# Optimization experiments

Measured on AMD Instinct MI355X. Metric: run time of the kernel, lower is better.

Reference implementation:

```python
"""One inference step (1 layer) of a hybrid decoder: parallel HGRN2 + sliding-window GQA-with-sinks branches merged by learned sigmoid gates, then a squared-ReLU MLP.

Inputs:
  x_prompt     (BATCH, SEQ, D_MODEL)          new prompt sequences, positions 0..SEQ-1
  x_sample     (DEC_BATCH, DEC_SEQ, D_MODEL)  new tokens at positions PAST_LEN..PAST_LEN+DEC_SEQ-1
  cache_swa_k  (DEPTH, DEC_BATCH, WB, N_KV, HEAD_DIM)   rotary-applied keys of the last WB=min(WINDOW,PAST_LEN) positions
  cache_swa_v  (DEPTH, DEC_BATCH, WB, N_KV, HEAD_DIM)   values of the last WB positions
  state_hgrn   (DEPTH, DEC_BATCH, HG_HEADS, HG_DK, HG_DV) HGRN2 recurrent matrix state after PAST_LEN tokens
  weights (leading DEPTH axis except hgrn_lb_logits (DEPTH+1, ...) and normf_w (D_MODEL,))
Outputs (tuple):
  y_prompt       (BATCH, SEQ, D_MODEL)
  y_sample       (DEC_BATCH, DEC_SEQ, D_MODEL)
  new_k_prompt   (DEPTH, BATCH, WINDOW, N_KV, HEAD_DIM)   window buffer left by the prompt
  new_v_prompt   (DEPTH, BATCH, WINDOW, N_KV, HEAD_DIM)
  new_s_prompt   (DEPTH, BATCH, HG_HEADS, HG_DK, HG_DV)
  new_k_sample   (DEPTH, DEC_BATCH, WB, N_KV, HEAD_DIM)   updated window buffer
  new_v_sample   (DEPTH, DEC_BATCH, WB, N_KV, HEAD_DIM)
  new_s_sample   (DEPTH, DEC_BATCH, HG_HEADS, HG_DK, HG_DV)
"""
import math
import jax, jax.numpy as jnp
from jax import lax
import numpy as np

D_MODEL = 1024
BATCH = 4
SEQ = 4096
DEPTH = 1
DEC_BATCH = 128
DEC_SEQ = 4
PAST_LEN = 16384

HG_HEADS = 4
HG_DK = 128
HG_DV = 128
HG_FWIDTH = HG_HEADS * HG_DK
HG_WIDTH = HG_HEADS * HG_DV
HG_CHUNK = 64
N_Q = 8
N_KV = 2
HEAD_DIM = 64
GROUP = N_Q // N_KV
WINDOW = 128
ROT_DIM = HEAD_DIM // 4
ROPE_THETA = 500000.0
SWA_WIDTH = N_Q * HEAD_DIM
D_FF = 4 * D_MODEL
EPS = 1e-6
NEG_INF = -1e30
IN_SPLITS = (HG_FWIDTH, HG_FWIDTH, HG_WIDTH, HG_WIDTH, SWA_WIDTH, N_KV * HEAD_DIM, N_KV * HEAD_DIM, D_MODEL, D_MODEL)
D_IN = sum(IN_SPLITS)


def _rmsnorm(x, w):
    xf = x.astype(jnp.float32)
    y = xf * lax.rsqrt(jnp.mean(xf * xf, axis=-1, keepdims=True) + EPS)
    return (y * w.astype(jnp.float32)).astype(x.dtype)


def _rotary(x, pos):
    half = ROT_DIM // 2
    inv = jnp.exp(-math.log(ROPE_THETA) * jnp.arange(half, dtype=jnp.float32) * (2.0 / ROT_DIM))
    ang = pos.astype(jnp.float32)[:, None] * inv[None, :]
    cos = jnp.cos(ang)[:, None, :].astype(x.dtype)
    sin = jnp.sin(ang)[:, None, :].astype(x.dtype)
    x1 = x[..., :half]
    x2 = x[..., half:ROT_DIM]
    return jnp.concatenate([x1 * cos - x2 * sin, x2 * cos + x1 * sin, x[..., ROT_DIM:]], axis=-1)


def _hgrn_recurrence(q, logf, k, v, s0, chunk):
    B, H, T, _ = q.shape
    n = T // chunk
    def blocks(t):
        return t.reshape(B, H, n, chunk, t.shape[-1]).transpose(2, 0, 1, 3, 4)
    causal = jnp.tril(jnp.ones((chunk, chunk), dtype=bool))[:, :, None]
    def step(S, inp):
        qc, lc, kc, vc = inp
        b = jnp.cumsum(lc, axis=-2)
        o_inter = jnp.einsum('bhcd,bhde->bhce', qc * jnp.exp(b), S)
        diff = b[..., :, None, :] - b[..., None, :, :]
        decay = jnp.exp(jnp.where(causal, diff, -jnp.inf))
        attn = jnp.einsum('bhtd,bhtsd,bhsd->bhts', qc, decay, kc)
        o_intra = jnp.einsum('bhts,bhse->bhte', attn, vc)
        bl = b[..., -1:, :]
        S_new = jnp.exp(bl[..., 0, :])[..., None] * S + jnp.einsum('bhsd,bhse->bhde', kc * jnp.exp(bl - b), vc)
        return S_new, o_inter + o_intra
    S, o = lax.scan(step, s0.astype(jnp.float32), (blocks(q), blocks(logf), blocks(k), blocks(v)))
    o = o.transpose(1, 2, 0, 3, 4).reshape(B, H, T, v.shape[-1])
    return o, S


def _sink_attention(q, k, v, mask, sinks):
    s = jnp.einsum('...qhgd,...khd->...hgqk', q.astype(jnp.float32), k.astype(jnp.float32)) * (HEAD_DIM ** -0.5)
    s = jnp.where(mask, s, NEG_INF)
    sink = jnp.broadcast_to(sinks.astype(jnp.float32).reshape(N_KV, GROUP, 1, 1), s.shape[:-1] + (1,))
    p = jax.nn.softmax(jnp.concatenate([s, sink], axis=-1), axis=-1)[..., :-1]
    return jnp.einsum('...hgqk,...khd->...qhgd', p.astype(v.dtype), v)


def _swa_prompt(q, k, v, sinks):
    B, T = q.shape[:2]
    nb = T // WINDOW
    qb = q.reshape(B, nb, WINDOW, N_KV, GROUP, HEAD_DIM)
    kb = k.reshape(B, nb, WINDOW, N_KV, HEAD_DIM)
    vb = v.reshape(B, nb, WINDOW, N_KV, HEAD_DIM)
    padw = ((0, 0), (1, 0), (0, 0), (0, 0), (0, 0))
    k2 = jnp.concatenate([jnp.pad(kb, padw)[:, :-1], kb], axis=2)
    v2 = jnp.concatenate([jnp.pad(vb, padw)[:, :-1], vb], axis=2)
    i = jnp.arange(WINDOW)[:, None]
    j = jnp.arange(2 * WINDOW)[None, :]
    rel = i + WINDOW - j
    kpos = (jnp.arange(nb)[:, None, None] - 1) * WINDOW + j[None]
    mask = (rel >= 0)[None] & (rel < WINDOW)[None] & (kpos >= 0)
    o = _sink_attention(qb, k2, v2, mask[:, None, None], sinks)
    return o.reshape(B, T, SWA_WIDTH)


def _swa_sample(q, k, v, ck, cv, sinks):
    Bd, Tn = q.shape[:2]
    wb = ck.shape[1]
    kall = jnp.concatenate([ck, k], axis=1)
    vall = jnp.concatenate([cv, v], axis=1)
    qpos = PAST_LEN + jnp.arange(Tn)
    kpos = PAST_LEN - wb + jnp.arange(wb + Tn)
    rel = qpos[:, None] - kpos[None, :]
    mask = (rel >= 0) & (rel < WINDOW)
    o = _sink_attention(q.reshape(Bd, Tn, N_KV, GROUP, HEAD_DIM), kall, vall, mask, sinks)
    return o.reshape(Bd, Tn, SWA_WIDTH), kall[:, -wb:], vall[:, -wb:]


def _layer(x, pos, ck, cv, s0, w_in, lb, hg_norm_w, sinks, w_up_a, w_up_b, w_o, n1, n2, w_ff1, w_ff2):
    B, T, _ = x.shape
    h = _rmsnorm(x, n1)
    z = h @ w_in
    hq, hf, hi, hg, sq, sk, sv, ga, gb = jnp.split(z, np.cumsum(IN_SPLITS)[:-1], axis=-1)
    f = lb + (1.0 - lb) * jax.nn.sigmoid(hf.astype(jnp.float32))
    def heads(t, d):
        return t.reshape(B, T, HG_HEADS, d).transpose(0, 2, 1, 3)
    o_hg, s_new = _hgrn_recurrence(heads(hq.astype(jnp.float32), HG_DK), heads(jnp.log(f), HG_DK),
                                   heads(1.0 - f, HG_DK), heads(hi.astype(jnp.float32), HG_DV),
                                   s0, math.gcd(T, HG_CHUNK))
    o_hg = _rmsnorm(o_hg.transpose(0, 2, 1, 3), hg_norm_w)
    y_a = (o_hg.reshape(B, T, HG_WIDTH).astype(x.dtype) * jax.nn.silu(hg)) @ w_up_a
    q = _rotary(sq.reshape(B, T, N_Q, HEAD_DIM), pos)
    k = _rotary(sk.reshape(B, T, N_KV, HEAD_DIM), pos)
    v = sv.reshape(B, T, N_KV, HEAD_DIM)
    if ck is None:
        o_b = _swa_prompt(q, k, v, sinks)
        nk, nv = k[:, -WINDOW:], v[:, -WINDOW:]
    else:
        o_b, nk, nv = _swa_sample(q, k, v, ck, cv, sinks)
    y_b = o_b @ w_up_b
    m = jax.nn.sigmoid(ga) * y_a + jax.nn.sigmoid(gb) * y_b
    x = x + m @ w_o
    h2 = _rmsnorm(x, n2)
    x = x + jnp.square(jax.nn.relu(h2 @ w_ff1)) @ w_ff2
    return x, nk, nv, s_new.astype(x.dtype)


def setup_inputs(seed: int = 0) -> dict:
    key = jax.random.key(seed)
    ks = jax.random.split(key, 18)
    f32 = jnp.float32
    wb = min(WINDOW, PAST_LEN)
    nrm = lambda k, s, sc: jax.random.normal(k, s, f32) * sc
    return {
        "x_prompt": nrm(ks[0], (BATCH, SEQ, D_MODEL), 1.0),
        "x_sample": nrm(ks[1], (DEC_BATCH, DEC_SEQ, D_MODEL), 1.0),
        "cache_swa_k": nrm(ks[2], (DEPTH, DEC_BATCH, wb, N_KV, HEAD_DIM), 1.0),
        "cache_swa_v": nrm(ks[3], (DEPTH, DEC_BATCH, wb, N_KV, HEAD_DIM), 1.0),
        "state_hgrn": nrm(ks[4], (DEPTH, DEC_BATCH, HG_HEADS, HG_DK, HG_DV), 0.3),
        "w_in": nrm(ks[5], (DEPTH, D_MODEL, D_IN), D_MODEL ** -0.5),
        "hgrn_lb_logits": nrm(ks[6], (DEPTH + 1, HG_FWIDTH), 0.5),
        "hgrn_norm_w": 1.0 + nrm(ks[7], (DEPTH, HG_HEADS, HG_DV), 0.02),
        "sinks": nrm(ks[8], (DEPTH, N_Q), 1.0),
        "w_up_a": nrm(ks[9], (DEPTH, HG_WIDTH, D_MODEL), HG_WIDTH ** -0.5),
        "w_up_b": nrm(ks[10], (DEPTH, SWA_WIDTH, D_MODEL), SWA_WIDTH ** -0.5),
        "w_o": nrm(ks[11], (DEPTH, D_MODEL, D_MODEL), D_MODEL ** -0.5),
        "norm1_w": 1.0 + nrm(ks[12], (DEPTH, D_MODEL), 0.02),
        "norm2_w": 1.0 + nrm(ks[13], (DEPTH, D_MODEL), 0.02),
        "w_ff1": nrm(ks[14], (DEPTH, D_MODEL, D_FF), D_MODEL ** -0.5),
        "w_ff2": nrm(ks[15], (DEPTH, D_FF, D_MODEL), D_FF ** -0.5),
        "normf_w": 1.0 + nrm(ks[16], (D_MODEL,), 0.02),
    }


def reference(x_prompt, x_sample, cache_swa_k, cache_swa_v, state_hgrn, w_in, hgrn_lb_logits, hgrn_norm_w,
              sinks, w_up_a, w_up_b, w_o, norm1_w, norm2_w, w_ff1, w_ff2, normf_w):
    lb_all = jnp.cumsum(jax.nn.softmax(hgrn_lb_logits.astype(jnp.float32), axis=0), axis=0)
    bp, tp = x_prompt.shape[:2]
    pos_p = jnp.arange(tp)
    pos_s = PAST_LEN + jnp.arange(x_sample.shape[1])
    xp, xs = x_prompt, x_sample
    kp_l, vp_l, sp_l, ks_l, vs_l, ss_l = [], [], [], [], [], []
    for l in range(DEPTH):
        wl = (w_in[l], lb_all[l], hgrn_norm_w[l], sinks[l], w_up_a[l], w_up_b[l], w_o[l],
              norm1_w[l], norm2_w[l], w_ff1[l], w_ff2[l])
        s0 = jnp.zeros((bp, HG_HEADS, HG_DK, HG_DV), jnp.float32)
        xp, kp, vp, sp = _layer(xp, pos_p, None, None, s0, *wl)
        xs, ksn, vsn, ssn = _layer(xs, pos_s, cache_swa_k[l], cache_swa_v[l], state_hgrn[l], *wl)
        kp_l.append(kp); vp_l.append(vp); sp_l.append(sp)
        ks_l.append(ksn); vs_l.append(vsn); ss_l.append(ssn)
    y_prompt = _rmsnorm(xp, normf_w)
    y_sample = _rmsnorm(xs, normf_w)
    return (y_prompt, y_sample, jnp.stack(kp_l), jnp.stack(vp_l), jnp.stack(sp_l),
            jnp.stack(ks_l), jnp.stack(vs_l), jnp.stack(ss_l))
```

## Files before the change

kernel.hip:

```cpp
#include <hip/hip_runtime.h>
#include <cstdio>
#include <cstdint>

#ifndef MK_N_LAUNCHES
#define MK_N_LAUNCHES 1
#endif

#define LAS __attribute__((address_space(3)))
#define GAS __attribute__((address_space(1)))
typedef unsigned short bf16_t;
typedef short bf16x8 __attribute__((ext_vector_type(8)));
typedef short s16x4 __attribute__((ext_vector_type(4)));
typedef float f32x4 __attribute__((ext_vector_type(4)));
typedef float f32x2 __attribute__((ext_vector_type(2)));
typedef unsigned u32x4 __attribute__((ext_vector_type(4)));
typedef unsigned u32x2 __attribute__((ext_vector_type(2)));
typedef __bf16 bf16x2_t __attribute__((ext_vector_type(2)));

constexpr int DM = 1024, SEQ = 4096, NB = 4, MP = NB * SEQ  , DB = 128, DT = 4, MS = DB * DT  , M = MP + MS  ;
constexpr int PAST = 16384, DIN = 4864, DFF = 4096, WIN = 128;
constexpr float EPS = 1e-6f;
constexpr int NPHASE = 10;
constexpr int N_LAUNCHES = MK_N_LAUNCHES;

// ... 177 lines not shown
}
__device__ __forceinline__ void xcd_barrier(const XcdBarrier& b) {
    asm volatile("s_waitcnt vmcnt(0)" ::: "memory");
    __syncthreads();
    if (threadIdx.x == 0) {
        unsigned* bar = b.bar;
        __builtin_amdgcn_s_waitcnt(0);
        unsigned nloc = b.st[0], nx = b.st[1];
        if (nloc == 0u) { xcd_barrier_complete(bar, b.x, nloc, nx); b.st[0] = nloc; b.st[1] = nx; }
        const unsigned old = xb_add(&bar[XB_XSUB(b.x)], 1u);
        const unsigned gen = old / nloc;
        if (old + 1u == (gen + 1u) * nloc) {
            __builtin_amdgcn_fence(__ATOMIC_RELEASE, "agent");
            asm volatile("s_waitcnt vmcnt(0)" ::: "memory");
            const unsigned og = xb_add(&bar[XB_TOP], 1u);
            const unsigned tg = og / nx;
            if (og + 1u == (tg + 1u) * nx) xb_add(&bar[XB_TOPGEN], 1u);
            else XB_SPIN(xb_ld(&bar[XB_TOPGEN]) == tg, bar);
            __builtin_amdgcn_fence(__ATOMIC_ACQUIRE, "agent");
            xb_add(&bar[XB_XGEN(b.x)], 1u);
            asm volatile("s_waitcnt vmcnt(0)" ::: "memory");
        } else {
            XB_SPIN(xb_ld(&bar[XB_XGEN(b.x)]) == gen, bar);
            __builtin_amdgcn_fence(__ATOMIC_ACQUIRE, "agent");
            asm volatile("s_waitcnt vmcnt(0)" ::: "memory");
        }
    }
    __syncthreads();
}

struct Frame {
    LAS unsigned char* lds;
    int tid, lane, wave, G, bid;
    const float *xp, *xs, *ck, *cv, *st, *w_in, *lbl, *hnw, *sinks, *w_ua, *w_ub, *w_o, *n1, *n2, *w_f1, *w_f2, *nf;
    float* out;
    bf16_t *Win_t, *Wua_t, *Wub_t, *Wo_t, *W1_t, *W2_t;
    float *LB, *GD, *SSQ1, *SSQ2, *LF; f32x2* ROT;
    bf16_t *XN, *DS, *MM, *X1B, *QH, *VH, *GH, *SQ, *SK, *SV, *GA, *GB, *HID;
};
__device__ __forceinline__ const float* xrow(const Frame& F, int row) { return row < MP ? F.xp + (size_t)row * DM : F.xs + (size_t)(row - MP) * DM; }
__device__ __forceinline__ int rot_index(int row) { return row < MP ? (row & (SEQ - 1)) : SEQ + (row & 3); }

__device__ __forceinline__ float wave_sum(float v) {
#pragma unroll
    for (int o = 1; o < 64; o <<= 1) v += __shfl_xor(v, o);
    return v;
}

__device__ __forceinline__ void p0_transpose_item(const float* W, int K, int N, bf16_t* WT, const float* ks, LAS float* scr, int item, int lane) {
    const int nblk = N / 32, kb = item / nblk, nb = item % nblk, k0 = 64 * kb, n0 = 32 * nb;
#pragma unroll 8
    for (int i = 0; i < 32; ++i) { const int kk = 2 * i + (lane >> 5); float w = W[(size_t)(k0 + kk) * N + n0 + (lane & 31)]; if (ks) w *= ks[k0 + kk]; scr[kk * 33 + (lane & 31)] = w; }
    asm volatile("s_waitcnt lgkmcnt(0)" ::: "memory");
    const int c = lane & 7;
#pragma unroll
    for (int j = 0; j < 4; ++j) { const int n = (lane >> 3) + 8 * j; const LAS float* s = scr + (8 * c) * 33 + n;
        u32x4 o; o.x = pk2(s[0 * 33], s[1 * 33]); o.y = pk2(s[2 * 33], s[3 * 33]); o.z = pk2(s[4 * 33], s[5 * 33]); o.w = pk2(s[6 * 33], s[7 * 33]);
        *(u32x4*)(WT + (size_t)(n0 + n) * K + k0 + 8 * c) = o; }
    asm volatile("s_waitcnt lgkmcnt(0)" ::: "memory");
}
__device__ __forceinline__ void p0_prologue(Frame& F) {
    LAS float* scr = (LAS float*)(F.lds + F.wave * 16384);
    const int gw = F.bid * NWAVES + F.wave, NGW = F.G * NWAVES;
    constexpr int I_IN = (DM / 64) * (DIN / 32), I_UA = (512 / 64) * (DM / 32), I_O = (DM / 64) * (DM / 32), I_1 = (DM / 64) * (DFF / 32), I_2 = (DFF / 64) * (DM / 32);
    constexpr int NITEMS = I_IN + 2 * I_UA + I_O + I_1 + I_2;
    for (int it = gw; it < NITEMS; it += NGW) {
        int r = it;
        if (r < I_IN) { p0_transpose_item(F.w_in, DM, DIN, F.Win_t, nullptr, scr, r, F.lane); continue; } r -= I_IN;
        if (r < I_UA) { p0_transpose_item(F.w_ua, 512, DM, F.Wua_t, nullptr, scr, r, F.lane); continue; } r -= I_UA;
        if (r < I_UA) { p0_transpose_item(F.w_ub, 512, DM, F.Wub_t, nullptr, scr, r, F.lane); continue; } r -= I_UA;
        if (r < I_O) { p0_transpose_item(F.w_o, DM, DM, F.Wo_t, nullptr, scr, r, F.lane); continue; } r -= I_O;
        if (r < I_1) { p0_transpose_item(F.w_f1, DM, DFF, F.W1_t, F.n2, scr, r, F.lane); continue; } r -= I_1;
        p0_transpose_item(F.w_f2, DFF, DM, F.W2_t, nullptr, scr, r, F.lane);
    }
    for (int m = gw; m < M; m += NGW) {
        const f32x4* xr = (const f32x4*)xrow(F, m) + F.lane; const f32x4* wn = (const f32x4*)F.n1 + F.lane;
        f32x4 v[4]; float s = 0.f;
#pragma unroll
        for (int j = 0; j < 4; ++j) { v[j] = xr[64 * j]; s += (v[j].x * v[j].x + v[j].y * v[j].y) + (v[j].z * v[j].z + v[j].w * v[j].w); }
        const float rstd = 1.0f / sqrtf(wave_sum(s) * (1.f / DM) + EPS);
        u32x2* o8 = (u32x2*)(F.XN + (size_t)m * DM) + F.lane;
#pragma unroll
        for (int j = 0; j < 4; ++j) { const f32x4 w = wn[64 * j]; u32x2 o; o.x = pk2(v[j].x * rstd * w.x, v[j].y * rstd * w.y); o.y = pk2(v[j].z * rstd * w.z, v[j].w * rstd * w.w); o8[64 * j] = o; }
    }
    const int gt = F.bid * (NWAVES * 64) + F.tid, NGT = F.G * NWAVES * 64;
    for (int i = gt; i < 512; i += NGT) { const float a = F.lbl[i], b = F.lbl[512 + i]; F.LB[i] = 1.0f / (1.0f + expf(b - a)); }
    for (int i = gt; i < (SEQ + DT) * 8; i += NGT) {
        const int pi = i >> 3, j = i & 7; const double pos = pi < SEQ ? (double)pi : (double)(PAST + (pi - SEQ));
        const double inv = exp(-13.122363377404328 * (double)j * 0.125);
        const double ang = pos * inv; F.ROT[i] = (f32x2){(float)cos(ang), (float)sin(ang)};
    }
}

using pg8::Unit;
struct EpiIn {
    bf16_t *QH, *VH, *GH, *SQ, *SK, *SV, *GA, *GB; float* LF; const float* LB; const f32x2* ROT;
    __device__ __forceinline__ void operator()(const f32x4 (&acc)[2][2][4][2], const Unit& u, int wr, int wc, int fr, int fq) const {
        const int pn = u.pn;
#pragma unroll
        for (int ai = 0; ai < 2; ++ai)
#pragma unroll
            for (int m = 0; m < 4; ++m) {
                const int row = u.pm * 256 + ai * 128 + wr * 64 + m * 16 + fr;
#pragma unroll
                for (int bj = 0; bj < 2; ++bj) {
                    const int col = pn * 256 + bj * 128 + wc * 32 + 8 * fq;
                    float v[8];
#pragma unroll
                    for (int j = 0; j < 4; ++j) { v[j] = acc[ai][bj][m][0][j]; v[4 + j] = acc[ai][bj][m][1][j]; }
                    bf16_t* dst = nullptr;
                    if (pn < 2) { dst = QH + (size_t)row * 512 + col; }
                    else if (pn < 4) {
                        const int c = col - 512; const f32x4 l0 = *(const f32x4*)(LB + c), l1 = *(const f32x4*)(LB + c + 4);
                        float lbv[8] = {l0.x, l0.y, l0.z, l0.w, l1.x, l1.y, l1.z, l1.w};
#pragma unroll
                        for (int j = 0; j < 8; ++j) v[j] = __logf(lbv[j] + (1.0f - lbv[j]) * sigmoidf_(v[j]));
                        float* d = LF + (size_t)row * 512 + c;
                        *(f32x4*)d = (f32x4){v[0], v[1], v[2], v[3]}; *(f32x4*)(d + 4) = (f32x4){v[4], v[5], v[6], v[7]};
                    }
                    else if (pn < 6) { dst = VH + (size_t)row * 512 + (col - 1024); }
                    else if (pn < 8) {
#pragma unroll
                        for (int j = 0; j < 8; ++j) v[j] = v[j] * sigmoidf_(v[j]);
                        dst = GH + (size_t)row * 512 + (col - 1536);
                    }
                    else if (pn < 11) {
                        const bool isv = (pn == 10 && bj == 1);
                        if (!isv && !(wc & 1)) {
                            const f32x2* rt = ROT + (size_t)rot_index(row) * 8;
                            float o[8];
#pragma unroll
                            for (int j = 0; j < 8; ++j) o[j] = __shfl_xor(v[j], 16);
                            if (fq < 2) {
#pragma unroll
                                for (int j = 0; j < 8; ++j) { const f32x2 cs = rt[j]; v[j] = (fq == 0) ? (v[j] * cs.x - o[j] * cs.y) : (v[j] * cs.x + o[j] * cs.y); }
                            }
                        }
                        if (pn < 10) dst = SQ + (size_t)row * 512 + (col - 2048);
                        else if (bj == 0) dst = SK + (size_t)row * 128 + (col - 2560);
                        else dst = SV + (size_t)row * 128 + (col - 2688);
                    }
                    else {
#pragma unroll
                        for (int j = 0; j < 8; ++j) v[j] = sigmoidf_(v[j]);
                        if (pn < 15) dst = GA + (size_t)row * 1024 + (col - 2816); else dst = GB + (size_t)row * 1024 + (col - 3840);
                    }
                    if (dst) { u32x4 w; w.x = pk2(v[0], v[1]); w.y = pk2(v[2], v[3]); w.z = pk2(v[4], v[5]); w.w = pk2(v[6], v[7]); *(u32x4*)dst = w; }
                }
            }
    }
};
struct EpiUp {
    bf16_t* MM; const bf16_t *GA, *GB;
    __device__ __forceinline__ void operator()(const f32x4 (&acc)[2][2][4][2], const Unit& u, int wr, int wc, int fr, int fq) const {
#pragma unroll
        for (int ai = 0; ai < 2; ++ai)
#pragma unroll
            for (int m = 0; m < 4; ++m) {
                const int row = u.pm * 256 + ai * 128 + wr * 64 + m * 16 + fr;
#pragma unroll
                for (int bj = 0; bj < 2; ++bj) {
                    const size_t off = (size_t)row * 1024 + u.pn * 256 + bj * 128 + wc * 32 + 8 * fq;
                    const u32x4 gt = *(const u32x4*)((u.z ? GB : GA) + off);
                    float v[8];
                    v[0] = acc[ai][bj][m][0][0] * bflo(gt.x); v[1] = acc[ai][bj][m][0][1] * bfhi(gt.x); v[2] = acc[ai][bj][m][0][2] * bflo(gt.y); v[3] = acc[ai][bj][m][0][3] * bfhi(gt.y);
                    v[4] = acc[ai][bj][m][1][0] * bflo(gt.z); v[5] = acc[ai][bj][m][1][1] * bfhi(gt.z); v[6] = acc[ai][bj][m][1][2] * bflo(gt.w); v[7] = acc[ai][bj][m][1][3] * bfhi(gt.w);
                    if (u.z) { const u32x4 p = *(const u32x4*)(MM + off);
                        v[0] += bflo(p.x); v[1] += bfhi(p.x); v[2] += bflo(p.y); v[3] += bfhi(p.y); v[4] += bflo(p.z); v[5] += bfhi(p.z); v[6] += bflo(p.w); v[7] += bfhi(p.w); }
                    u32x4 w; w.x = pk2(v[0], v[1]); w.y = pk2(v[2], v[3]); w.z = pk2(v[4], v[5]); w.w = pk2(v[6], v[7]); *(u32x4*)(MM + off) = w;
                }
            }
    }
};
struct EpiWo {
    const float *xp, *xs; float* out; bf16_t* X1B; float* SSQ;
    __device__ __forceinline__ void operator()(const f32x4 (&acc)[2][2][4][2], const Unit& u, int wr, int wc, int fr, int fq) const {
#pragma unroll
        for (int ai = 0; ai < 2; ++ai)
#pragma unroll
            for (int m = 0; m < 4; ++m) {
                const int row = u.pm * 256 + ai * 128 + wr * 64 + m * 16 + fr;
                const float* xr = row < MP ? xp + (size_t)row * DM : xs + (size_t)(row - MP) * DM;
                float ss = 0.f;
#pragma unroll
                for (int bj = 0; bj < 2; ++bj) {
                    const int col = u.pn * 256 + bj * 128 + wc * 32 + 8 * fq;
                    const f32x4 a = *(const f32x4*)(xr + col) + acc[ai][bj][m][0], b = *(const f32x4*)(xr + col + 4) + acc[ai][bj][m][1];
                    ss += (a.x * a.x + a.y * a.y) + (a.z * a.z + a.w * a.w) + (b.x * b.x + b.y * b.y) + (b.z * b.z + b.w * b.w);
                    float* o = out + (size_t)row * DM + col; *(f32x4*)o = a; *(f32x4*)(o + 4) = b;
                    u32x4 w; w.x = pk2(a.x, a.y); w.y = pk2(a.z, a.w); w.z = pk2(b.x, b.y); w.w = pk2(b.z, b.w); *(u32x4*)(X1B + (size_t)row * DM + col) = w;
                }
                ss += __shfl_xor(ss, 16); ss += __shfl_xor(ss, 32);
                if (fq == 0) SSQ[(size_t)row * 16 + u.pn * 4 + wc] = ss;
            }
    }
};
__device__ __forceinline__ float row_rstd(const float* SSQ, int row) {
    const f32x4* p = (const f32x4*)(SSQ + (size_t)row * 16); const f32x4 a = p[0], b = p[1], c = p[2], d = p[3];
    const float s = ((a.x + a.y) + (a.z + a.w)) + ((b.x + b.y) + (b.z + b.w)) + ((c.x + c.y) + (c.z + c.w)) + ((d.x + d.y) + (d.z + d.w));
    return 1.0f / sqrtf(s * (1.f / DM) + EPS);
}
struct EpiFf1 {
    bf16_t* HID; const float* SSQ;
    __device__ __forceinline__ void operator()(const f32x4 (&acc)[2][2][4][2], const Unit& u, int wr, int wc, int fr, int fq) const {
#pragma unroll
        for (int ai = 0; ai < 2; ++ai)
#pragma unroll
            for (int m = 0; m < 4; ++m) {
                const int row = u.pm * 256 + ai * 128 + wr * 64 + m * 16 + fr;
                const float rs = row_rstd(SSQ, row);
#pragma unroll
                for (int bj = 0; bj < 2; ++bj) {
                    float v[8];
#pragma unroll
                    for (int j = 0; j < 4; ++j) { v[j] = acc[ai][bj][m][0][j]; v[4 + j] = acc[ai][bj][m][1][j]; }
#pragma unroll
                    for (int j = 0; j < 8; ++j) { const float t = fmaxf(v[j] * rs, 0.f); v[j] = t * t; }
                    u32x4 w; w.x = pk2(v[0], v[1]); w.y = pk2(v[2], v[3]); w.z = pk2(v[4], v[5]); w.w = pk2(v[6], v[7]);
                    *(u32x4*)(HID + (size_t)row * DFF + u.pn * 256 + bj * 128 + wc * 32 + 8 * fq) = w;
                }
            }
    }
};
struct EpiFf2 {
    float* out; float* SSQ;
    __device__ __forceinline__ void operator()(const f32x4 (&acc)[2][2][4][2], const Unit& u, int wr, int wc, int fr, int fq) const {
#pragma unroll
        for (int ai = 0; ai < 2; ++ai)
#pragma unroll
            for (int m = 0; m < 4; ++m) {
                const int row = u.pm * 256 + ai * 128 + wr * 64 + m * 16 + fr;
                float ss = 0.f;
#pragma unroll
                for (int bj = 0; bj < 2; ++bj) {
                    float* o = out + (size_t)row * DM + u.pn * 256 + bj * 128 + wc * 32 + 8 * fq;
                    const f32x4 a = *(const f32x4*)o + acc[ai][bj][m][0], b = *(const f32x4*)(o + 4) + acc[ai][bj][m][1];
                    ss += (a.x * a.x + a.y * a.y) + (a.z * a.z + a.w * a.w) + (b.x * b.x + b.y * b.y) + (b.z * b.z + b.w * b.w);
                    *(f32x4*)o = a; *(f32x4*)(o + 4) = b;
                }
                ss += __shfl_xor(ss, 16); ss += __shfl_xor(ss, 32);
                if (fq == 0) SSQ[(size_t)row * 16 + u.pn * 4 + wc] = ss;
            }
    }
};

__device__ __forceinline__ void chunk_cumsum(const float* LFp  , LAS float* PART, int tq, int d, float (&lfv)[16], float (&cs)[16], float& pre, float& tot, float& mid) {
    const float* p = LFp + (size_t)(16 * tq) * 512 + d;
#pragma unroll
    for (int i = 0; i < 16; ++i) lfv[i] = p[(size_t)i * 512];
    float run = 0.f;
#pragma unroll
    for (int i = 0; i < 16; ++i) { run += lfv[i]; cs[i] = run; }
    PART[tq * 128 + d] = run;
    __syncthreads();
    const float p0 = PART[d], p1 = PART[128 + d], p2 = PART[256 + d], p3 = PART[384 + d];
    mid = p0 + p1; tot = (p0 + p1) + (p2 + p3);
    pre = tq == 0 ? 0.f : (tq == 1 ? p0 : (tq == 2 ? p0 + p1 : (p0 + p1) + p2));
}
__device__ __forceinline__ void fill_vt(const bf16_t* VHp  , LAS bf16_t* VT, int tid) {
    const int t = tid & 63, ech = tid >> 6;
    const u32x4* src = (const u32x4*)(VHp + (size_t)t * 512 + 16 * ech);
    const u32x4 a = src[0], b = src[1];
    const unsigned w[8] = {a.x, a.y, a.z, a.w, b.x, b.y, b.z, b.w};
#pragma unroll
    for (int j = 0; j < 8; ++j) { VT[(16 * ech + 2 * j) * 72 + t] = (bf16_t)(w[j] & 0xffffu); VT[(16 * ech + 2 * j + 1) * 72 + t] = (bf16_t)(w[j] >> 16); }
}

__device__ __forceinline__ void hgrn_pass1(Frame& F, int item) {
    const int tid = F.tid, lane = F.lane, w = F.wave, fr = lane & 15, fq = lane >> 4;
    const int bh = item >> 6, c = item & 63, b = bh >> 2, h = bh & 3, R0 = b * SEQ + c * 64;
    LAS float* PART = (LAS float*)F.lds; LAS bf16_t* KT = (LAS bf16_t*)(F.lds + 2048); LAS bf16_t* VT = (LAS bf16_t*)(F.lds + 2048 + 18432);
    const int tq = tid >> 7, d = tid & 127;
    float lfv[16], cs[16], pre, tot, mid;
    chunk_cumsum(F.LF + (size_t)R0 * 512 + h * 128, PART, tq, d, lfv, cs, pre, tot, mid);
    {
        unsigned pk[8];
#pragma unroll
        for (int i = 0; i < 8; ++i) {
            const float k0 = (1.0f - __expf(lfv[2 * i])) * __expf(tot - (pre + cs[2 * i])), k1 = (1.0f - __expf(lfv[2 * i + 1])) * __expf(tot - (pre + cs[2 * i + 1]));
            pk[i] = pk2(k0, k1);
        }
        LAS u32x4* dst = (LAS u32x4*)(KT + d * 72 + 16 * tq);
        dst[0] = (u32x4){pk[0], pk[1], pk[2], pk[3]}; dst[1] = (u32x4){pk[4], pk[5], pk[6], pk[7]};
        if (tq == 0) F.GD[(size_t)item * 128 + d] = __expf(tot);
    }
    fill_vt(F.VH + (size_t)R0 * 512 + h * 128, VT, tid);
    __syncthreads();
    bf16x8 a[2];
#pragma unroll
    for (int ks = 0; ks < 2; ++ks) a[ks] = *(const LAS bf16x8*)(KT + (16 * w + fr) * 72 + 32 * ks + 8 * fq);
    bf16_t* dsb = F.DS + (size_t)item * 16384;
#pragma unroll
    for (int et = 0; et < 8; ++et) {
        f32x4 acc = {0.f, 0.f, 0.f, 0.f};
#pragma unroll
        for (int ks = 0; ks < 2; ++ks) { const bf16x8 bb = *(const LAS bf16x8*)(VT + (16 * et + fr) * 72 + 32 * ks + 8 * fq); acc = MFMA16(a[ks], bb, acc); }
        u32x2 o; o.x = pk2(acc[0], acc[1]); o.y = pk2(acc[2], acc[3]);
        *(u32x2*)(dsb + (16 * et + fr) * 128 + 16 * w + 4 * fq) = o;
    }
    __syncthreads();
}

__device__ __forceinline__ void hgrn_pass2(Frame& F) {
    if (F.tid >= 128) return;
    const int gt = F.bid * 128 + F.tid;
    if (gt >= 16 * 128 * 16) return;
    const int bh = gt >> 11, rem = gt & 2047, e = rem >> 4, d8 = (rem & 15) * 8;
    float S[8];
#pragma unroll
    for (int i = 0; i < 8; ++i) S[i] = 0.f;
    for (int c = 0; c < 64; c += 4) {
        u32x4 dv[4]; f32x4 g0[4], g1[4];
#pragma unroll
        for (int k = 0; k < 4; ++k) {
            const size_t it = (size_t)bh * 64 + c + k;
            dv[k] = *(const u32x4*)(F.DS + it * 16384 + e * 128 + d8);
            g0[k] = *(const f32x4*)(F.GD + it * 128 + d8); g1[k] = *(const f32x4*)(F.GD + it * 128 + d8 + 4);
        }
#pragma unroll
        for (int k = 0; k < 4; ++k) {
            const size_t it = (size_t)bh * 64 + c + k;
            u32x4 o; o.x = pk2(S[0], S[1]); o.y = pk2(S[2], S[3]); o.z = pk2(S[4], S[5]); o.w = pk2(S[6], S[7]);
            *(u32x4*)(F.DS + it * 16384 + e * 128 + d8) = o;
            S[0] = g0[k].x * S[0] + bflo(dv[k].x); S[1] = g0[k].y * S[1] + bfhi(dv[k].x); S[2] = g0[k].z * S[2] + bflo(dv[k].y); S[3] = g0[k].w * S[3] + bfhi(dv[k].y);
            S[4] = g1[k].x * S[4] + bflo(dv[k].z); S[5] = g1[k].y * S[5] + bfhi(dv[k].z); S[6] = g1[k].z * S[6] + bflo(dv[k].w); S[7] = g1[k].w * S[7] + bfhi(dv[k].w);
        }
    }
    float* o = F.out + O_NSP + (size_t)bh * 16384 + (size_t)d8 * 128 + e;
#pragma unroll
    for (int i = 0; i < 8; ++i) o[(size_t)i * 128] = S[i];
}

__device__ __forceinline__ void hgrn_pass3(Frame& F, int item) {
    const int tid = F.tid, lane = F.lane, w = F.wave, fr = lane & 15, fq = lane >> 4;
    const int bh = item >> 6, c = item & 63, b = bh >> 2, h = bh & 3, R0 = b * SEQ + c * 64;
    LAS float* PART = (LAS float*)F.lds;
    LAS bf16_t* QI = (LAS bf16_t*)(F.lds + 2048); LAS bf16_t* QA = (LAS bf16_t*)(F.lds + 19456); LAS bf16_t* KA = (LAS bf16_t*)(F.lds + 36864);
    LAS bf16_t* VT = (LAS bf16_t*)(F.lds + 54272); LAS bf16_t* AT = (LAS bf16_t*)(F.lds + 72704); LAS float* RED = (LAS float*)(F.lds + 81920);
    const int tq = tid >> 7, d = tid & 127;
    float lfv[16], cs[16], pre, tot, mid;
    float qv[16];
    { const bf16_t* qp = F.QH + (size_t)(R0 + 16 * tq) * 512 + h * 128 + d;
#pragma unroll
      for (int i = 0; i < 16; ++i) qv[i] = bf2f(qp[(size_t)i * 512]); }
    chunk_cumsum(F.LF + (size_t)R0 * 512 + h * 128, PART, tq, d, lfv, cs, pre, tot, mid);
#pragma unroll
    for (int i = 0; i < 16; ++i) {
        const int t = 16 * tq + i; const float bb = pre + cs[i];
        const float qi = qv[i] * __expf(bb), qa = qv[i] * __expf(bb - mid), ka = (1.0f - __expf(lfv[i])) * __expf(mid - bb);
        QI[t * 136 + d] = (bf16_t)(pk2(qi, 0.f) & 0xffffu); QA[t * 136 + d] = (bf16_t)(pk2(qa, 0.f) & 0xffffu); KA[t * 136 + d] = (bf16_t)(pk2(ka, 0.f) & 0xffffu);
    }
    fill_vt(F.VH + (size_t)R0 * 512 + h * 128, VT, tid);
    __syncthreads();
    {
        const int tt = w & 3;
#pragma unroll
        for (int si = 0; si < 2; ++si) {
            const int st = 2 * (w >> 2) + si;
            f32x4 acc = {0.f, 0.f, 0.f, 0.f};
            if (st <= tt) {
#pragma unroll
                for (int ks = 0; ks < 4; ++ks) {
                    const bf16x8 aa = *(const LAS bf16x8*)(KA + (16 * st + fr) * 136 + 32 * ks + 8 * fq);
                    const bf16x8 bb = *(const LAS bf16x8*)(QA + (16 * tt + fr) * 136 + 32 * ks + 8 * fq);
                    acc = MFMA16(aa, bb, acc);
                }
            }
            const int t = 16 * tt + fr, s0 = 16 * st + 4 * fq;
            float p[4];
#pragma unroll
            for (int r = 0; r < 4; ++r) p[r] = (s0 + r <= t) ? acc[r] : 0.f;
            u32x2 o; o.x = pk2(p[0], p[1]); o.y = pk2(p[2], p[3]);
            *(LAS u32x2*)(AT + t * 72 + s0) = o;
        }
    }
    __syncthreads();
    f32x4 oacc[4];
#pragma unroll
    for (int tt = 0; tt < 4; ++tt) oacc[tt] = (f32x4){0.f, 0.f, 0.f, 0.f};
    {
        const bf16_t* sp = F.DS + (size_t)item * 16384 + (size_t)(16 * w + fr) * 128 + 8 * fq;
#pragma unroll
        for (int ks = 0; ks < 4; ++ks) {
            const bf16x8 aa = *(const bf16x8*)(sp + 32 * ks);
#pragma unroll
            for (int tt = 0; tt < 4; ++tt) { const bf16x8 bb = *(const LAS bf16x8*)(QI + (16 * tt + fr) * 136 + 32 * ks + 8 * fq); oacc[tt] = MFMA16(aa, bb, oacc[tt]); }
        }
#pragma unroll
        for (int ks = 0; ks < 2; ++ks) {
            const bf16x8 aa = *(const LAS bf16x8*)(VT + (16 * w + fr) * 72 + 32 * ks + 8 * fq);
#pragma unroll
            for (int tt = 0; tt < 4; ++tt) { const bf16x8 bb = *(const LAS bf16x8*)(AT + (16 * tt + fr) * 72 + 32 * ks + 8 * fq); oacc[tt] = MFMA16(aa, bb, oacc[tt]); }
        }
    }
#pragma unroll
    for (int tt = 0; tt < 4; ++tt) {
        float p = (oacc[tt][0] * oacc[tt][0] + oacc[tt][1] * oacc[tt][1]) + (oacc[tt][2] * oacc[tt][2] + oacc[tt][3] * oacc[tt][3]);
// ... 112 lines not shown
    const int tid = F.tid, bs = item >> 2, h = item & 3;
    LAS float* RED = (LAS float*)F.lds;
    LAS float* RED2 = (LAS float*)(F.lds + 32768);
    const int e4 = tid & 31, dg = tid >> 5;
    const float* sp = F.st + ((size_t)item * 128 + 8 * dg) * 128 + 4 * e4;
    f32x4 S[8];
#pragma unroll
    for (int i = 0; i < 8; ++i) S[i] = *(const f32x4*)(sp + (size_t)i * 128);
#pragma unroll
    for (int t = 0; t < 4; ++t) {
        const size_t rb = (size_t)(MP + bs * 4 + t) * 512 + h * 128;
        const u32x2 vv = *(const u32x2*)(F.VH + rb + 4 * e4);
        const f32x4 v = {bflo(vv.x), bfhi(vv.x), bflo(vv.y), bfhi(vv.y)};
        const f32x4 l0 = *(const f32x4*)(F.LF + rb + 8 * dg), l1 = *(const f32x4*)(F.LF + rb + 8 * dg + 4);
        const u32x4 qq = *(const u32x4*)(F.QH + rb + 8 * dg);
        const float lf[8] = {l0.x, l0.y, l0.z, l0.w, l1.x, l1.y, l1.z, l1.w};
        const float q[8] = {bflo(qq.x), bfhi(qq.x), bflo(qq.y), bfhi(qq.y), bflo(qq.z), bfhi(qq.z), bflo(qq.w), bfhi(qq.w)};
        f32x4 po = {0.f, 0.f, 0.f, 0.f};
#pragma unroll
        for (int i = 0; i < 8; ++i) { const float f = __expf(lf[i]), k = 1.0f - f; S[i] = S[i] * f + v * k; po += S[i] * q[i]; }
        *(LAS f32x4*)(RED + (t * 16 + dg) * 128 + 4 * e4) = po;
    }
    float* op = F.out + O_NSS + ((size_t)item * 128 + 8 * dg) * 128 + 4 * e4;
#pragma unroll
    for (int i = 0; i < 8; ++i) *(f32x4*)(op + (size_t)i * 128) = S[i];
    __syncthreads();
    const int t = tid >> 7, e = tid & 127;
    float o = 0.f;
#pragma unroll
    for (int g = 0; g < 16; ++g) o += RED[(t * 16 + g) * 128 + e];
    const float ss = wave_sum(o * o);
    if (F.lane == 0) RED2[t * 2 + (F.wave & 1)] = ss;
    __syncthreads();
    const float rs = 1.0f / sqrtf((RED2[t * 2] + RED2[t * 2 + 1]) * (1.f / 128.f) + EPS);
    const size_t off = (size_t)(MP + bs * 4 + t) * 512 + h * 128 + e;
    F.QH[off] = (bf16_t)(pk2(o * rs * F.hnw[h * 128 + e] * bf2f(F.GH[off]), 0.f) & 0xffffu);
    __syncthreads();
}

__device__ __forceinline__ void swa_sample(Frame& F, int item) {
    const int tid = F.tid, lane = F.lane, w = F.wave, bs = item >> 1, kvh = item & 1;
    LAS float* Kf = (LAS float*)F.lds;
    LAS float* Vf = (LAS float*)(F.lds + 34560);
    LAS float* Qf = (LAS float*)(F.lds + 68352);
    LAS float* P = (LAS float*)(F.lds + 72512);
    for (int i = tid; i < 132 * 64; i += 512) {
        const int j = i >> 6, dd = i & 63; float kv, vv;
        if (j < 128) { const size_t o = ((size_t)(bs * 128 + j) * 2 + kvh) * 64 + dd; kv = F.ck[o]; vv = F.cv[o]; }
        else { const size_t o = (size_t)(MP + bs * 4 + (j - 128)) * 128 + kvh * 64 + dd; kv = bf2f(F.SK[o]); vv = bf2f(F.SV[o]); }
        Kf[j * 65 + dd] = kv; Vf[j * 64 + dd] = vv;
        if (j >= 4) { const size_t o = ((size_t)(bs * 128 + (j - 4)) * 2 + kvh) * 64 + dd; F.out[O_NKS + o] = kv; F.out[O_NVS + o] = vv; }
    }
    for (int i = tid; i < 16 * 64; i += 512) { const int qr = i >> 6, dd = i & 63, t = qr >> 2, g = qr & 3;
        Qf[qr * 65 + dd] = bf2f(F.SQ[(size_t)(MP + bs * 4 + t) * 512 + (4 * kvh + g) * 64 + dd]); }
    __syncthreads();
    {
        const int qr = tid & 15, jj = tid >> 4, t = qr >> 2;
#pragma unroll 1
        for (int m = 0; m < 5; ++m) {
            const int j = jj + 32 * m;
            if (j < 132) {
                float s = 0.f;
#pragma unroll 16
                for (int dd = 0; dd < 64; ++dd) s += Qf[qr * 65 + dd] * Kf[j * 65 + dd];
                const bool ok = (j >= t + 1) && (j <= t + 128);
                P[qr * 136 + j] = ok ? s * 0.125f : -1e30f;
            }
        }
    }
    __syncthreads();
    {
        const int qr = 2 * w + (lane >> 5), l32 = lane & 31;
        float sv[5]; float mx = -1e30f;
#pragma unroll
        for (int m = 0; m < 5; ++m) { const int j = l32 + 32 * m; sv[m] = (j < 132) ? P[qr * 136 + j] : -1e30f; mx = fmaxf(mx, sv[m]); }
#pragma unroll
        for (int o = 1; o < 32; o <<= 1) mx = fmaxf(mx, __shfl_xor(mx, o));
        const float sink = F.sinks[4 * kvh + (qr & 3)];
        mx = fmaxf(mx, sink);
        float sum = 0.f;
#pragma unroll
        for (int m = 0; m < 5; ++m) { sv[m] = __expf(sv[m] - mx); sum += sv[m]; }
#pragma unroll
        for (int o = 1; o < 32; o <<= 1) sum += __shfl_xor(sum, o);
        const float inv = 1.0f / (sum + __expf(sink - mx));
#pragma unroll
        for (int m = 0; m < 5; ++m) { const int j = l32 + 32 * m; if (j < 132) P[qr * 136 + j] = sv[m] * inv; }
    }
    __syncthreads();
    {
        const int qr = tid >> 5, d2 = (tid & 31) * 2, t = qr >> 2, g = qr & 3;
        float o0 = 0.f, o1 = 0.f;
#pragma unroll 4
        for (int j = 0; j < 132; ++j) { const float p = P[qr * 136 + j]; o0 += p * Vf[j * 64 + d2]; o1 += p * Vf[j * 64 + d2 + 1]; }
        *(unsigned*)(F.SQ + (size_t)(MP + bs * 4 + t) * 512 + (4 * kvh + g) * 64 + d2) = pk2(o0, o1);
    }
    __syncthreads();
}

__device__ __forceinline__ void final_norm(Frame& F) {
    const int gw = F.bid * NWAVES + F.wave, NGW = F.G * NWAVES;
    for (int m = gw; m < M; m += NGW) {
        const float rs = row_rstd(F.SSQ2, m);
        f32x4* xr = (f32x4*)(F.out + (size_t)m * DM) + F.lane; const f32x4* wn = (const f32x4*)F.nf + F.lane;
#pragma unroll
        for (int j = 0; j < 4; ++j) { const f32x4 v = xr[64 * j], wv = wn[64 * j]; xr[64 * j] = (f32x4){v.x * rs * wv.x, v.y * rs * wv.y, v.z * rs * wv.z, v.w * rs * wv.w}; }
    }
}

struct Args { const float* in[17]; float* out; unsigned char* ws; int ph_lo, ph_hi, li, pad; };
__global__ void __launch_bounds__(NWAVES * 64, 2) fwd(Args args) {
    extern __shared__ __attribute__((aligned(16))) unsigned char lds[];
    Frame F;
    F.lds = (LAS unsigned char*)lds;
    F.tid = threadIdx.x; F.lane = F.tid & 63; F.wave = __builtin_amdgcn_readfirstlane(F.tid >> 6); F.G = gridDim.x; F.bid = blockIdx.x;
    unsigned char* ws = args.ws;
    F.xp = args.in[0]; F.xs = args.in[1]; F.ck = args.in[2]; F.cv = args.in[3]; F.st = args.in[4]; F.w_in = args.in[5]; F.lbl = args.in[6]; F.hnw = args.in[7]; F.sinks = args.in[8];
    F.w_ua = args.in[9]; F.w_ub = args.in[10]; F.w_o = args.in[11]; F.n1 = args.in[12]; F.n2 = args.in[13]; F.w_f1 = args.in[14]; F.w_f2 = args.in[15]; F.nf = args.in[16];
    F.out = args.out;
    F.Win_t = (bf16_t*)(ws + WS_WIN); F.Wua_t = (bf16_t*)(ws + WS_WUA); F.Wub_t = (bf16_t*)(ws + WS_WUB); F.Wo_t = (bf16_t*)(ws + WS_WO); F.W1_t = (bf16_t*)(ws + WS_W1); F.W2_t = (bf16_t*)(ws + WS_W2);
    F.LB = (float*)(ws + WS_LB); F.ROT = (f32x2*)(ws + WS_ROT); F.GD = (float*)(ws + WS_GD); F.SSQ1 = (float*)(ws + WS_SSQ1); F.SSQ2 = (float*)(ws + WS_SSQ2); F.LF = (float*)(ws + WS_LF);
    F.XN = (bf16_t*)(ws + WS_XN); F.DS = (bf16_t*)(ws + WS_XN); F.MM = (bf16_t*)(ws + WS_XN); F.X1B = (bf16_t*)(ws + WS_LF);
    F.QH = (bf16_t*)(ws + WS_QH); F.VH = (bf16_t*)(ws + WS_VH); F.GH = (bf16_t*)(ws + WS_GH); F.SQ = (bf16_t*)(ws + WS_SQ); F.SK = (bf16_t*)(ws + WS_SK); F.SV = (bf16_t*)(ws + WS_SV);
    F.GA = (bf16_t*)(ws + WS_GA); F.GB = (bf16_t*)(ws + WS_GB); F.HID = (bf16_t*)(ws + WS_HID);
    for (int u = F.tid; u < (LDS_BYTES - LDSCTL_OFF) / 4; u += NWAVES * 64) ((LAS unsigned*)(F.lds + LDSCTL_OFF))[u] = 0u;
    __syncthreads();
    unsigned* ctl = (unsigned*)(ws + WS_CTL);
    XcdBarrier bar; bar.bar = ctl + CW_BAR; bar.x = 0; bar.st = nullptr;
    if (N_LAUNCHES == 1) bar = xcd_barrier_post(ctl + CW_BAR, (volatile LAS unsigned*)(F.lds + MISC_OFF) + 8);
    const int lo = args.ph_lo, hi = args.ph_hi;
#define IN(k) (lo <= (k) && (k) < hi)
#define SEAM(k) do { if (IN(k) && IN((k) + 1)) xcd_barrier(bar); } while (0)

    if (IN(0)) { p0_prologue(F); }
    SEAM(0);
    if (IN(1)) {
        pg8::Gemm g{F.XN, F.Win_t, F.XN, F.Win_t, DM}; pg8::StaticOrder S; S.init(M, DIN, F.G, F.bid, 0);
        EpiIn E{F.QH, F.VH, F.GH, F.SQ, F.SK, F.SV, F.GA, F.GB, F.LF, F.LB, F.ROT};
        pg8::gemm_phase<EpiIn>(F.lds, g, S, E);
    }
    SEAM(1);
    if (IN(2)) {
        for (int it = F.bid; it < 1024; it += F.G) hgrn_pass1(F, it);
        for (int it = F.bid; it < 256; it += F.G) swa_prompt(F, it);
        for (int it = F.bid; it < 512; it += F.G) hgrn_sample(F, it);
        for (int it = F.bid; it < 256; it += F.G) swa_sample(F, it);
    }
    SEAM(2);
    if (IN(3)) { hgrn_pass2(F); }
    SEAM(3);
    if (IN(4)) { for (int it = F.bid; it < 1024; it += F.G) hgrn_pass3(F, it); }
    SEAM(4);
    if (IN(5)) {
        pg8::Gemm g{F.QH, F.Wua_t, F.SQ, F.Wub_t, 512}; pg8::StaticOrder S; S.init(M, DM, F.G, F.bid, 1);
        EpiUp E{F.MM, F.GA, F.GB};
        pg8::gemm_phase<EpiUp>(F.lds, g, S, E);
    }
    SEAM(5);
    if (IN(6)) {
        pg8::Gemm g{F.MM, F.Wo_t, F.MM, F.Wo_t, DM}; pg8::StaticOrder S; S.init(M, DM, F.G, F.bid, 0);
        EpiWo E{F.xp, F.xs, F.out, F.X1B, F.SSQ1};
        pg8::gemm_phase<EpiWo>(F.lds, g, S, E);
    }
    SEAM(6);
    if (IN(7)) {
        pg8::Gemm g{F.X1B, F.W1_t, F.X1B, F.W1_t, DM}; pg8::StaticOrder S; S.init(M, DFF, F.G, F.bid, 0);
        EpiFf1 E{F.HID, F.SSQ1};
        pg8::gemm_phase<EpiFf1>(F.lds, g, S, E);
    }
    SEAM(7);
    if (IN(8)) {
        pg8::Gemm g{F.HID, F.W2_t, F.HID, F.W2_t, DFF}; pg8::StaticOrder S; S.init(M, DM, F.G, F.bid, 0);
        EpiFf2 E{F.out, F.SSQ2};
        pg8::gemm_phase<EpiFf2>(F.lds, g, S, E);
    }
    SEAM(8);
    if (IN(9)) { final_norm(F); }
#undef IN
#undef SEAM
}

extern "C" void kernel_launch(void* const* d_in, const int* in_sizes, int n_in, void* d_out, int out_size, void* d_ws, size_t ws_size, hipStream_t stream) {
    static int grid = 0;
    if (grid == 0) {
        if (n_in != 17 || in_sizes[0] != MP * DM || ws_size < WS_END) { fprintf(stderr, "kernel_launch: unexpected shapes (n_in %d, in0 %d, ws %zu); nothing launched\n", n_in, n_in > 0 ? in_sizes[0] : -1, ws_size); grid = -1; return; }
        int dev = 0, cus = 0, per_cu = 0;
        if (hipGetDevice(&dev) != hipSuccess || hipDeviceGetAttribute(&cus, hipDeviceAttributeMultiprocessorCount, dev) != hipSuccess) { grid = -1; return; }
        if (hipFuncSetAttribute((const void*)fwd, hipFuncAttributeMaxDynamicSharedMemorySize, LDS_BYTES) != hipSuccess) { fprintf(stderr, "kernel_launch: hipFuncSetAttribute failed\n"); grid = -1; return; }
        if (hipOccupancyMaxActiveBlocksPerMultiprocessor(&per_cu, (const void*)fwd, NWAVES * 64, LDS_BYTES) != hipSuccess || per_cu < 1) { fprintf(stderr, "kernel_launch: occupancy query says %d blocks per CU\n", per_cu); per_cu = 1; }
        (void)hipGetLastError();
        grid = cus;
    }
    if (grid < 0) return;
    (void)hipMemsetAsync((char*)d_ws + WS_CTL, 0, CTL_ZERO_BYTES, stream);
    Args a{};
    for (int i = 0; i < 17; ++i) a.in[i] = (const float*)d_in[i];
    a.out = (float*)d_out; a.ws = (unsigned char*)d_ws;
    if (N_LAUNCHES == 1) {
        a.ph_lo = 0; a.ph_hi = NPHASE; a.li = 0;
        hipLaunchKernelGGL(fwd, dim3(grid), dim3(NWAVES * 64), LDS_BYTES, stream, a);
    } else {
        for (int li = 0; li < NPHASE; ++li) { a.ph_lo = li; a.ph_hi = li + 1; a.li = li; hipLaunchKernelGGL(fwd, dim3(grid), dim3(NWAVES * 64), LDS_BYTES, stream, a); }
    }
}
```

Baseline: 1.039 ms.

## Split decode-row GEMMs into separate small-tile split-K mini GEMM

The four post-mixer GEMM phases now run the big 256x256-tile kernel only over prompt rows (MP). The 512 decode rows are handled by a new register-only mini GEMM with 32-row tiles and split-K across waves, reduced through LDS, with per-epilogue m4/mss hooks. The aim is to avoid padding the decode tail into mostly-empty 256-row tiles and to spread that small work over all CUs, at the cost of an extra LDS reduction and duplicated epilogue logic.

```diff
diff --git a/kernel.hip b/kernel.hip
--- a/kernel.hip
+++ b/kernel.hip
@@ -353,6 +353,12 @@
 };
 struct EpiUp {
     bf16_t* MM; const bf16_t *GA, *GB;
+    __device__ __forceinline__ float m4(int row, int col, const f32x4& a, const f32x4& b) const {
+        const size_t off = (size_t)row * 1024 + col; const u32x2 ga = *(const u32x2*)(GA + off), gb = *(const u32x2*)(GB + off);
+        u32x2 o; o.x = pk2(a.x * bflo(ga.x) + b.x * bflo(gb.x), a.y * bfhi(ga.x) + b.y * bfhi(gb.x)); o.y = pk2(a.z * bflo(ga.y) + b.z * bflo(gb.y), a.w * bfhi(ga.y) + b.w * bfhi(gb.y));
+        *(u32x2*)(MM + off) = o; return 0.f;
+    }
+    __device__ __forceinline__ void mss(int, int, float) const {}
     __device__ __forceinline__ void operator()(const f32x4 (&acc)[2][2][4][2], const Unit& u, int wr, int wc, int fr, int fq) const {
 #pragma unroll
         for (int ai = 0; ai < 2; ++ai)
@@ -375,6 +381,14 @@
 };
 struct EpiWo {
     const float *xp, *xs; float* out; bf16_t* X1B; float* SSQ;
+    __device__ __forceinline__ float m4(int row, int col, const f32x4& acc, const f32x4&) const {
+        const float* xr = row < MP ? xp + (size_t)row * DM : xs + (size_t)(row - MP) * DM;
+        const f32x4 a = *(const f32x4*)(xr + col) + acc;
+        *(f32x4*)(out + (size_t)row * DM + col) = a;
+        u32x2 w; w.x = pk2(a.x, a.y); w.y = pk2(a.z, a.w); *(u32x2*)(X1B + (size_t)row * DM + col) = w;
+        return (a.x * a.x + a.y * a.y) + (a.z * a.z + a.w * a.w);
+    }
+    __device__ __forceinline__ void mss(int row, int slot, float ss) const { SSQ[(size_t)row * 16 + slot] = ss; }
     __device__ __forceinline__ void operator()(const f32x4 (&acc)[2][2][4][2], const Unit& u, int wr, int wc, int fr, int fq) const {
 #pragma unroll
         for (int ai = 0; ai < 2; ++ai)
@@ -403,6 +417,12 @@
 }
 struct EpiFf1 {
     bf16_t* HID; const float* SSQ;
+    __device__ __forceinline__ float m4(int row, int col, const f32x4& acc, const f32x4&) const {
+        const float rs = row_rstd(SSQ, row);
+        const float t0 = fmaxf(acc.x * rs, 0.f), t1 = fmaxf(acc.y * rs, 0.f), t2 = fmaxf(acc.z * rs, 0.f), t3 = fmaxf(acc.w * rs, 0.f);
+        u32x2 w; w.x = pk2(t0 * t0, t1 * t1); w.y = pk2(t2 * t2, t3 * t3); *(u32x2*)(HID + (size_t)row * DFF + col) = w; return 0.f;
+    }
+    __device__ __forceinline__ void mss(int, int, float) const {}
     __device__ __forceinline__ void operator()(const f32x4 (&acc)[2][2][4][2], const Unit& u, int wr, int wc, int fr, int fq) const {
 #pragma unroll
         for (int ai = 0; ai < 2; ++ai)
@@ -425,6 +445,11 @@
 };
 struct EpiFf2 {
     float* out; float* SSQ;
+    __device__ __forceinline__ float m4(int row, int col, const f32x4& acc, const f32x4&) const {
+        float* o = out + (size_t)row * DM + col; const f32x4 a = *(const f32x4*)o + acc; *(f32x4*)o = a;
+        return (a.x * a.x + a.y * a.y) + (a.z * a.z + a.w * a.w);
+    }
+    __device__ __forceinline__ void mss(int row, int slot, float ss) const { SSQ[(size_t)row * 16 + slot] = ss; }
     __device__ __forceinline__ void operator()(const f32x4 (&acc)[2][2][4][2], const Unit& u, int wr, int wc, int fr, int fq) const {
 #pragma unroll
         for (int ai = 0; ai < 2; ++ai)
@@ -444,6 +469,74 @@
             }
     }
 };
+
+struct MiniBuf { bf16x8 a[2][4], b[2][4]; };
+template <int NT, int NPASS, class Epi>
+__device__ __forceinline__ void mini_gemm(Frame& F, const bf16_t* A0, const bf16_t* B0, const bf16_t* A1, const bf16_t* B1, const int K, const Epi& E) {
+    constexpr int NCS = NT / 32, KS = 8 / NCS, LDR = NT + 4;
+    const int tid = F.tid, lane = F.lane, w = F.wave, fr = lane & 15, fq = lane >> 4;
+    const int cs = w % NCS, kq = w / NCS;
+    const int klen = K / KS, kbeg = kq * klen, nb = klen / 128;
+    LAS float* RED = (LAS float*)F.lds;
+    for (int tile = F.bid; tile < 256; tile += F.G) {
+        const int xcd = tile & 7, idx = tile >> 3, ct = xcd * 2 + (idx & 1), mt = idx >> 1;
+        const int row0 = MP + 32 * mt, col0 = NT * ct + 32 * cs;
+        f32x4 acc[NPASS][2][2];
+#pragma unroll
+        for (int p = 0; p < NPASS; ++p)
+#pragma unroll
+            for (int i = 0; i < 2; ++i)
+#pragma unroll
+                for (int j = 0; j < 2; ++j) acc[p][i][j] = (f32x4){0.f, 0.f, 0.f, 0.f};
+#pragma unroll
+        for (int p = 0; p < NPASS; ++p) {
+            const bf16_t* Ap = (p ? A1 : A0) + (size_t)(row0 + fr) * K + kbeg + 8 * fq;
+            const bf16_t* Bp = (p ? B1 : B0) + (size_t)(col0 + fr) * K + kbeg + 8 * fq;
+#define MG_LOAD(buf, kk) do { _Pragma("unroll") for (int s_ = 0; s_ < 4; ++s_) _Pragma("unroll") for (int i_ = 0; i_ < 2; ++i_) { \
+                buf.a[i_][s_] = *(const bf16x8*)(Ap + (size_t)(16 * i_) * K + (kk) + 32 * s_); buf.b[i_][s_] = *(const bf16x8*)(Bp + (size_t)(16 * i_) * K + (kk) + 32 * s_); } } while (0)
+#define MG_COMP(buf) do { _Pragma("unroll") for (int s_ = 0; s_ < 4; ++s_) _Pragma("unroll") for (int i_ = 0; i_ < 2; ++i_) _Pragma("unroll") for (int j_ = 0; j_ < 2; ++j_) \
+                acc[p][i_][j_] = MFMA16(buf.b[j_][s_], buf.a[i_][s_], acc[p][i_][j_]); } while (0)
+            MiniBuf b0, b1;
+            MG_LOAD(b0, 0);
+            if (nb == 1) { MG_COMP(b0); }
+            else {
+                for (int i = 0; i < nb; i += 2) {
+                    MG_LOAD(b1, (i + 1) * 128);
+                    MG_COMP(b0);
+                    const int k2 = (i + 2 < nb) ? (i + 2) * 128 : 0;
+                    MG_LOAD(b0, k2);
+                    MG_COMP(b1);
+                }
+            }
+#undef MG_LOAD
+#undef MG_COMP
+        }
+        if (KS == 1) {
+#pragma unroll
+            for (int i = 0; i < 2; ++i)
+#pragma unroll
+                for (int j = 0; j < 2; ++j) (void)E.m4(row0 + 16 * i + fr, col0 + 16 * j + 4 * fq, acc[0][i][j], acc[NPASS - 1][i][j]);
+        } else {
+#pragma unroll
+            for (int p = 0; p < NPASS; ++p)
+#pragma unroll
+                for (int i = 0; i < 2; ++i)
+#pragma unroll
+                    for (int j = 0; j < 2; ++j) *(LAS f32x4*)(RED + ((kq * NPASS + p) * 32 + 16 * i + fr) * LDR + 32 * cs + 16 * j + 4 * fq) = acc[p][i][j];
+            __syncthreads();
+            const int row = tid >> 4, c4 = (tid & 15) * 4;
+            f32x4 v[NPASS];
+#pragma unroll
+            for (int p = 0; p < NPASS; ++p) { v[p] = (f32x4){0.f, 0.f, 0.f, 0.f};
+#pragma unroll
+                for (int q = 0; q < KS; ++q) v[p] += *(const LAS f32x4*)(RED + ((q * NPASS + p) * 32 + row) * LDR + c4); }
+            float ss = E.m4(row0 + row, NT * ct + c4, v[0], v[NPASS - 1]);
+            ss += __shfl_xor(ss, 1); ss += __shfl_xor(ss, 2); ss += __shfl_xor(ss, 4); ss += __shfl_xor(ss, 8);
+            if ((tid & 15) == 0) E.mss(row0 + row, ct, ss);
+            __syncthreads();
+        }
+    }
+}
 
 __device__ __forceinline__ void chunk_cumsum(const float* LFp  , LAS float* PART, int tq, int d, float (&lfv)[16], float (&cs)[16], float& pre, float& tot, float& mid) {
     const float* p = LFp + (size_t)(16 * tq) * 512 + d;
@@ -862,27 +955,31 @@
     if (IN(4)) { for (int it = F.bid; it < 1024; it += F.G) hgrn_pass3(F, it); }
     SEAM(4);
     if (IN(5)) {
-        pg8::Gemm g{F.QH, F.Wua_t, F.SQ, F.Wub_t, 512}; pg8::StaticOrder S; S.init(M, DM, F.G, F.bid, 1);
+        pg8::Gemm g{F.QH, F.Wua_t, F.SQ, F.Wub_t, 512}; pg8::StaticOrder S; S.init(MP, DM, F.G, F.bid, 1);
         EpiUp E{F.MM, F.GA, F.GB};
         pg8::gemm_phase<EpiUp>(F.lds, g, S, E);
+        mini_gemm<64, 2, EpiUp>(F, F.QH, F.Wua_t, F.SQ, F.Wub_t, 512, E);
     }
     SEAM(5);
     if (IN(6)) {
-        pg8::Gemm g{F.MM, F.Wo_t, F.MM, F.Wo_t, DM}; pg8::StaticOrder S; S.init(M, DM, F.G, F.bid, 0);
+        pg8::Gemm g{F.MM, F.Wo_t, F.MM, F.Wo_t, DM}; pg8::StaticOrder S; S.init(MP, DM, F.G, F.bid, 0);
         EpiWo E{F.xp, F.xs, F.out, F.X1B, F.SSQ1};
         pg8::gemm_phase<EpiWo>(F.lds, g, S, E);
+        mini_gemm<64, 1, EpiWo>(F, F.MM, F.Wo_t, F.MM, F.Wo_t, DM, E);
     }
     SEAM(6);
     if (IN(7)) {
-        pg8::Gemm g{F.X1B, F.W1_t, F.X1B, F.W1_t, DM}; pg8::StaticOrder S; S.init(M, DFF, F.G, F.bid, 0);
+        pg8::Gemm g{F.X1B, F.W1_t, F.X1B, F.W1_t, DM}; pg8::StaticOrder S; S.init(MP, DFF, F.G, F.bid, 0);
         EpiFf1 E{F.HID, F.SSQ1};
         pg8::gemm_phase<EpiFf1>(F.lds, g, S, E);
+        mini_gemm<256, 1, EpiFf1>(F, F.X1B, F.W1_t, F.X1B, F.W1_t, DM, E);
     }
     SEAM(7);
     if (IN(8)) {
-        pg8::Gemm g{F.HID, F.W2_t, F.HID, F.W2_t, DFF}; pg8::StaticOrder S; S.init(M, DM, F.G, F.bid, 0);
+        pg8::Gemm g{F.HID, F.W2_t, F.HID, F.W2_t, DFF}; pg8::StaticOrder S; S.init(MP, DM, F.G, F.bid, 0);
         EpiFf2 E{F.out, F.SSQ2};
         pg8::gemm_phase<EpiFf2>(F.lds, g, S, E);
+        mini_gemm<64, 1, EpiFf2>(F, F.HID, F.W2_t, F.HID, F.W2_t, DFF, E);
     }
     SEAM(8);
     if (IN(9)) { final_norm(F); }
```

After: 954.5 us. 8.1% less time.
